# Optimization experiments

Hardware: AMD Instinct MI355X
Metric: run time of the kernel (lower is better)

Reference implementation:

```python
import jax
import jax.numpy as jnp
from jax import lax
import numpy as np

D_MODEL = 1024
BATCH = 8
SEQ = 2048
DEPTH = 1
DEC_BATCH = 16
DEC_SEQ = 32
PAST_LEN = 1024

CHUNK = 64
A_HEADS = 8
A_HEAD_DIM = 64
A_WIDTH = A_HEADS * A_HEAD_DIM
BAND_CHUNKS = 8
MAX_REL = 128
B_HEADS = 4
B_HEAD_DIM = 128
B_WIDTH = B_HEADS * B_HEAD_DIM
CONV_W = 4
IN_WIDTH = 3 * A_WIDTH + 4 * B_WIDTH + 2 * B_HEADS + 2 * D_MODEL
MEM_TOKENS = 256
X_HEADS = 4
X_HEAD_DIM = D_MODEL // X_HEADS
PEER_HEADS = 8
N_KEYS = 128
N_EXPERTS = N_KEYS * N_KEYS
PEER_TOPK = 16
PEER_QDIM = 256
PEER_HALF = PEER_QDIM // 2
PEER_BLOCK = 128
EPS = 1e-6


def rms_norm(x, g):
    xf = x.astype(jnp.float32)
    r = lax.rsqrt(jnp.mean(xf * xf, axis=-1, keepdims=True) + EPS)
    return (xf * r).astype(x.dtype) * g.astype(x.dtype)


def _split_in(z):
    sizes = [A_WIDTH] * 3 + [B_WIDTH] * 4 + [2 * B_HEADS, D_MODEL, D_MODEL]
    bounds = [int(b) for b in np.cumsum(sizes)[:-1]]
    return jnp.split(z, bounds, axis=-1)


def _rel_bias(rel_bias, q_pos, k_pos):
    rel = jnp.clip(q_pos[..., :, None] - k_pos[..., None, :], -MAX_REL, MAX_REL) + MAX_REL
    return rel_bias[:, rel].astype(jnp.float32)


def band_attention_prompt(q, k, v, rel_bias):
    bsz, t, h, dh = q.shape
    nc = t // CHUNK
    width = (BAND_CHUNKS + 1) * CHUNK
    pad = BAND_CHUNKS * CHUNK
    kp = jnp.pad(k, ((0, 0), (pad, 0), (0, 0), (0, 0)))
    vp = jnp.pad(v, ((0, 0), (pad, 0), (0, 0), (0, 0)))
    band = jnp.arange(nc)[:, None] * CHUNK + jnp.arange(width)[None, :]
    kb = kp[:, band]
    vb = vp[:, band]
    q_pos = jnp.arange(nc)[:, None] * CHUNK + jnp.arange(CHUNK)[None, :]
    k_pos = band - pad
    s = jnp.einsum('bcqhd,bckhd->bhcqk', q.reshape(bsz, nc, CHUNK, h, dh), kb).astype(jnp.float32)
    s = s * (dh ** -0.5) + _rel_bias(rel_bias, q_pos, k_pos)[None]
    s = jnp.where((k_pos >= 0)[None, None, :, None, :], s, -jnp.inf)
    p = jax.nn.softmax(s, axis=-1).astype(v.dtype)
    o = jnp.einsum('bhcqk,bckhd->bcqhd', p, vb)
    return o.reshape(bsz, t, h * dh)


def band_attention_cached(q, k, v, k_prev, v_prev, rel_bias):
    bsz, s_len, h, dh = q.shape
    past = k_prev.shape[1]
    kk = jnp.concatenate([k_prev, k], axis=1)
    vv = jnp.concatenate([v_prev, v], axis=1)
    q_pos = past + jnp.arange(s_len)
    k_pos = jnp.arange(past + s_len)
    s = jnp.einsum('bqhd,bkhd->bhqk', q, kk).astype(jnp.float32)
    s = s * (dh ** -0.5) + _rel_bias(rel_bias, q_pos, k_pos)[None]
    p = jax.nn.softmax(s, axis=-1).astype(v.dtype)
    o = jnp.einsum('bhqk,bkhd->bqhd', p, vv)
    return o.reshape(bsz, s_len, h * dh)


def causal_conv(u, prev, w, b):
    t = u.shape[1]
    up = jnp.concatenate([prev, u], axis=1)
    out = b + sum(up[:, j:j + t] * w[j] for j in range(CONV_W))
    return out, up[:, up.shape[1] - (CONV_W - 1):]


def mlstm_chunk(C0, n0, m0, q, k, v, ig, lf):
    L = q.shape[1]
    b = jnp.cumsum(lf, axis=1)
    dm = b[:, :, None, :] - b[:, None, :, :] + ig[:, None, :, :]
    causal = jnp.tril(jnp.ones((L, L), dtype=bool))
    dm = jnp.where(causal[None, :, :, None], dm, -jnp.inf)
    inter = b + m0[:, None, :]
    m = jnp.maximum(dm.max(axis=2), inter)
    w_intra = jnp.exp(dm - m[:, :, None, :])
    w_inter = jnp.exp(inter - m)
    a = jnp.einsum('bthd,bshd->btsh', q, k) * w_intra
    num = jnp.einsum('btsh,bshd->bthd', a, v) + w_inter[..., None] * jnp.einsum('bthk,bhkv->bthv', q, C0)
    den = a.sum(axis=2) + w_inter * jnp.einsum('bthk,bhk->bth', q, n0)
    h = num / jnp.maximum(jnp.abs(den), jnp.exp(-m))[..., None]
    bl = b[:, -1]
    wk = bl[:, None, :] - b + ig
    ml = jnp.maximum(bl + m0, wk.max(axis=1))
    a0 = jnp.exp(bl + m0 - ml)
    ws = jnp.exp(wk - ml[:, None, :])
    C = a0[..., None, None] * C0 + jnp.einsum('bsh,bshk,bshv->bhkv', ws, k, v)
    n = a0[..., None] * n0 + jnp.einsum('bsh,bshk->bhk', ws, k)
    return h, (C, n, ml)


def mlstm_prompt(q, k, v, ig, lf):
    bsz, t, h, d = q.shape
    nc = t // CHUNK

    def to_blocks(a):
        return jnp.moveaxis(a.reshape((bsz, nc, CHUNK) + a.shape[2:]), 1, 0)

    init = (jnp.zeros((bsz, h, d, d), jnp.float32), jnp.zeros((bsz, h, d), jnp.float32),
            jnp.zeros((bsz, h), jnp.float32))

    def step(carry, xs):
        out, carry = mlstm_chunk(*carry, *xs)
        return carry, out

    carry, hs = lax.scan(step, init, (to_blocks(q), to_blocks(k), to_blocks(v), to_blocks(ig), to_blocks(lf)))
    return jnp.moveaxis(hs, 0, 1).reshape(bsz, t, h, d), carry


def memory_kv(mem, g_mem, w_mk, w_mv):
    bsz, m, _ = mem.shape
    mn = rms_norm(mem, g_mem)
    return ((mn @ w_mk).reshape(bsz, m, X_HEADS, X_HEAD_DIM),
            (mn @ w_mv).reshape(bsz, m, X_HEADS, X_HEAD_DIM))


def cross_attention(h, mem_k, mem_v, w_cq, w_co):
    bsz, t, _ = h.shape
    q = (h @ w_cq).reshape(bsz, t, X_HEADS, X_HEAD_DIM)
    s = jnp.einsum('bthd,bmhd->bhtm', q, mem_k).astype(jnp.float32) * (X_HEAD_DIM ** -0.5)
    p = jax.nn.softmax(s, axis=-1).astype(mem_v.dtype)
    o = jnp.einsum('bhtm,bmhd->bthd', p, mem_v).reshape(bsz, t, D_MODEL)
    return o @ w_co


def peer_ffn(h, w_pq, sub_keys, peer_u, peer_v):
    bsz, t, d = h.shape
    xf = h.reshape(bsz * t, d)
    n = xf.shape[0]
    nb = -(-n // PEER_BLOCK)
    xf = jnp.pad(xf, ((0, nb * PEER_BLOCK - n), (0, 0)))

    def block(xb):
        p = xb.shape[0]
        q = (xb @ w_pq).reshape(p, PEER_HEADS, 2, PEER_HALF)
        s = jnp.einsum('phcd,hckd->phck', q, sub_keys)
        sv, si = lax.top_k(s, PEER_TOPK)
        cand = sv[:, :, 0, :, None] + sv[:, :, 1, None, :]
        cidx = si[:, :, 0, :, None] * N_KEYS + si[:, :, 1, None, :]
        cv, ci = lax.top_k(cand.reshape(p, PEER_HEADS, PEER_TOPK * PEER_TOPK), PEER_TOPK)
        eidx = jnp.take_along_axis(cidx.reshape(p, PEER_HEADS, PEER_TOPK * PEER_TOPK), ci, axis=-1)
        g = jax.nn.softmax(cv.astype(jnp.float32), axis=-1).astype(xb.dtype)
        act = jax.nn.gelu(jnp.einsum('phkd,pd->phk', peer_u[eidx], xb), approximate=False)
        return jnp.einsum('phk,phkd->pd', g * act, peer_v[eidx])

    out = lax.map(block, xf.reshape(nb, PEER_BLOCK, d))
    return out.reshape(nb * PEER_BLOCK, d)[:n].reshape(bsz, t, d)


def _layer(x, mem_k, mem_v, a_k_prev, a_v_prev, conv_prev, C0, n0, m0,
           g_mix, w_in, conv_w, conv_b, b_if, g_head, rel_bias, w_a_up, w_b_up, w_out,
           g_cross, w_cq, w_co, g_ffn, w_pq, sub_keys, peer_u, peer_v):
    first = a_k_prev is None
    bsz, t, _ = x.shape
    f32 = jnp.float32
    h = rms_norm(x, g_mix)
    qa, ka, va, qb, kb, vb, ob, if_pre, ga, gb = _split_in(h @ w_in)
    qa = qa.reshape(bsz, t, A_HEADS, A_HEAD_DIM)
    ka = ka.reshape(bsz, t, A_HEADS, A_HEAD_DIM)
    va = va.reshape(bsz, t, A_HEADS, A_HEAD_DIM)
    if first:
        out_a = band_attention_prompt(qa, ka, va, rel_bias)
        keep = min(BAND_CHUNKS * CHUNK, t)
        new_ak, new_av = ka[:, t - keep:], va[:, t - keep:]
        conv_prev = jnp.zeros((bsz, CONV_W - 1, 2 * B_WIDTH), x.dtype)
    else:
        out_a = band_attention_cached(qa, ka, va, a_k_prev, a_v_prev, rel_bias)
        new_ak, new_av = ka, va
    qk_b, new_conv = causal_conv(jnp.concatenate([qb, kb], axis=-1), conv_prev, conv_w, conv_b)
    qb, kb = jnp.split(jax.nn.silu(qk_b), 2, axis=-1)
    qb = qb.reshape(bsz, t, B_HEADS, B_HEAD_DIM).astype(f32)
    kb = kb.reshape(bsz, t, B_HEADS, B_HEAD_DIM).astype(f32) * (B_HEAD_DIM ** -0.5)
    vb = vb.reshape(bsz, t, B_HEADS, B_HEAD_DIM).astype(f32)
    gates = (if_pre + b_if).astype(f32)
    ig = gates[..., :B_HEADS]
    lf = jax.nn.log_sigmoid(gates[..., B_HEADS:])
    if first:
        hb, (C, n, m) = mlstm_prompt(qb, kb, vb, ig, lf)
    else:
        hb, (C, n, m) = mlstm_chunk(C0.astype(f32), n0.astype(f32), m0.astype(f32), qb, kb, vb, ig, lf)
    hb = rms_norm(hb, g_head.reshape(B_HEADS, B_HEAD_DIM).astype(f32)).astype(x.dtype)
    hb = jax.nn.sigmoid(ob) * hb.reshape(bsz, t, B_WIDTH)
    mixed = jax.nn.sigmoid(ga) * (out_a @ w_a_up) + jax.nn.sigmoid(gb) * (hb @ w_b_up)
    x = x + mixed @ w_out
    x = x + cross_attention(rms_norm(x, g_cross), mem_k, mem_v, w_cq, w_co)
    x = x + peer_ffn(rms_norm(x, g_ffn), w_pq, sub_keys, peer_u, peer_v)
    return x, (new_ak, new_av, new_conv, C.astype(x.dtype), n.astype(x.dtype), m.astype(x.dtype))


def setup_inputs(seed: int = 0) -> dict:
    key = jax.random.key(seed)
    ks = iter(jax.random.split(key, 40))
    f32 = jnp.float32

    def nrm(shape, scale):
        return jax.random.normal(next(ks), shape, f32) * scale

    def gain(shape):
        return 1.0 + nrm(shape, 0.02)

    a_cache = min(BAND_CHUNKS * CHUNK, PAST_LEN)
    b_if = jnp.concatenate([nrm((DEPTH, B_HEADS), 0.1),
                            jnp.linspace(3.0, 6.0, B_HEADS, dtype=f32)[None] + nrm((DEPTH, B_HEADS), 0.1)], axis=-1)
    return {
        'x_prompt': nrm((BATCH, SEQ, D_MODEL), 1.0),
        'x_sample': nrm((DEC_BATCH, DEC_SEQ, D_MODEL), 1.0),
        'mem_prompt': nrm((BATCH, MEM_TOKENS, D_MODEL), 1.0),
        'cache_a_k': nrm((DEPTH, DEC_BATCH, a_cache, A_HEADS, A_HEAD_DIM), 1.0),
        'cache_a_v': nrm((DEPTH, DEC_BATCH, a_cache, A_HEADS, A_HEAD_DIM), 1.0),
        'state_b_conv': nrm((DEPTH, DEC_BATCH, CONV_W - 1, 2 * B_WIDTH), 1.0),
        'state_b_C': nrm((DEPTH, DEC_BATCH, B_HEADS, B_HEAD_DIM, B_HEAD_DIM), 0.1),
        'state_b_n': nrm((DEPTH, DEC_BATCH, B_HEADS, B_HEAD_DIM), 0.1),
        'state_b_m': nrm((DEPTH, DEC_BATCH, B_HEADS), 0.5),
        'cache_mem_k': nrm((DEPTH, DEC_BATCH, MEM_TOKENS, X_HEADS, X_HEAD_DIM), 1.0),
        'cache_mem_v': nrm((DEPTH, DEC_BATCH, MEM_TOKENS, X_HEADS, X_HEAD_DIM), 1.0),
        'g_mix': gain((DEPTH, D_MODEL)),
        'w_in': nrm((DEPTH, D_MODEL, IN_WIDTH), D_MODEL ** -0.5),
        'conv_w': nrm((DEPTH, CONV_W, 2 * B_WIDTH), 0.5),
        'conv_b': nrm((DEPTH, 2 * B_WIDTH), 0.02),
        'b_if': b_if,
# ... rest of the reference not shown
```

## Files before the change

### kernel.hip

```cpp
#include <hip/hip_runtime.h>
#include <hip/hip_cooperative_groups.h>
#include <cstdio>
#include <cstring>
namespace cg = cooperative_groups;

#ifndef COOP
#define COOP 1
#endif

typedef unsigned short u16;
typedef unsigned int u32;
typedef __attribute__((ext_vector_type(8))) short bf16x8;
typedef __attribute__((ext_vector_type(4))) float f32x4;
#define MFMA(a, b, c) __builtin_amdgcn_mfma_f32_16x16x32_bf16(a, b, c, 0, 0, 0)

constexpr int NT = 16896;
constexpr int NP = 16384;
constexpr int ZLD = 3712;
constexpr int NPHASE = 16;
constexpr int HLD = 1152;
constexpr int WLD5 = 640;
constexpr int PQLD = 2176;
constexpr int VLD = 17024;

// ... 90 lines not shown
__device__ __forceinline__ u32 row16_umax(u32 v) {
  v = umax2(v, dppu<0xB1>(v)); v = umax2(v, dppu<0x4E>(v)); v = umax2(v, dppu<0x141>(v)); v = umax2(v, dppu<0x140>(v));
  return v;
}
__device__ __forceinline__ float wave_sum(float v) {
  v = row16_sum(v);
  v += __shfl_xor(v, 16);
  v += __shfl_xor(v, 32);
  return v;
}
__device__ __forceinline__ u32 ordk(float f) {
  u32 u = __float_as_uint(f);
  return u ^ ((u32)((int)u >> 31) | 0x80000000u);
}
__device__ __forceinline__ float unordk(u32 k) { return __uint_as_float(k ^ ((~(u32)((int)k >> 31)) | 0x80000000u)); }
__device__ __forceinline__ float sigmoidf_(float x) { return __builtin_amdgcn_rcpf(1.f + __expf(-x)); }
__device__ __forceinline__ uint4 zero4() { return make_uint4(0, 0, 0, 0); }

__device__ __forceinline__ void transpose_tile(const float* __restrict__ src, int src_ld, int k0, int c0, int col_lim,
                               u16* __restrict__ dst, int dst_ld, int dst_r0, float* tile) {
  const int tid = threadIdx.x, c = tid & 63, r4 = tid >> 6;
  {
    float tv[16];
    const int cc0 = c < col_lim ? c : 0;
#pragma unroll
    for (int i = 0; i < 16; i++) tv[i] = src[(size_t)(k0 + r4 + 4 * i) * src_ld + c0 + cc0];
#pragma unroll
    for (int i = 0; i < 16; i++) tile[(r4 + 4 * i) * 65 + c] = (c < col_lim) ? tv[i] : 0.f;
  }
  __syncthreads();
#pragma unroll 4
  for (int i = 0; i < 16; i++) {
    int cc = r4 + 4 * i;
    dst[(size_t)(dst_r0 + cc) * dst_ld + k0 + c] = f2bf(tile[c * 65 + cc]);
  }
  __syncthreads();
}

__device__ __forceinline__ void rms_row_to_bf16(const float* __restrict__ src, const float* __restrict__ g,
                                                u16* __restrict__ dst, int lane) {
  float4 v[4];
  float ss = 0.f;
#pragma unroll
  for (int i = 0; i < 4; i++) {
    v[i] = ((const float4*)src)[lane + 64 * i];
    ss += v[i].x * v[i].x + v[i].y * v[i].y + v[i].z * v[i].z + v[i].w * v[i].w;
  }
  ss = wave_sum(ss);
  float r = rsqrtf(ss * (1.f / 1024.f) + 1e-6f);
#pragma unroll
  for (int i = 0; i < 4; i++) {
    float4 gg = ((const float4*)g)[lane + 64 * i];
    uint2 o;
    o.x = pack2(v[i].x * r * gg.x, v[i].y * r * gg.y);
    o.y = pack2(v[i].z * r * gg.z, v[i].w * r * gg.w);
    ((uint2*)dst)[lane + 64 * i] = o;
  }
}

__device__ __forceinline__ void cvt_bf16(const float* __restrict__ src, u16* __restrict__ dst, size_t n) {
  size_t n8 = n >> 3;
  for (size_t i = (size_t)blockIdx.x * 256 + threadIdx.x; i < n8; i += (size_t)gridDim.x * 256) {
    float4 a = ((const float4*)src)[2 * i], b = ((const float4*)src)[2 * i + 1];
    uint4 o;
    o.x = pack2(a.x, a.y); o.y = pack2(a.z, a.w); o.z = pack2(b.x, b.y); o.w = pack2(b.z, b.w);
    ((uint4*)dst)[i] = o;
  }
}

__device__ __forceinline__ void cvt_fp8(const float* __restrict__ src, unsigned char* __restrict__ dst, size_t n, float scale) {
  size_t n16 = n >> 4;
  for (size_t i = (size_t)blockIdx.x * 256 + threadIdx.x; i < n16; i += (size_t)gridDim.x * 256) {
    const float4* sp = (const float4*)src + 4 * i;
    float4 a = sp[0], b = sp[1], c = sp[2], d = sp[3];
    int w0 = 0, w1 = 0, w2 = 0, w3 = 0;
    w0 = __builtin_amdgcn_cvt_pk_fp8_f32(a.x * scale, a.y * scale, w0, false);
    w0 = __builtin_amdgcn_cvt_pk_fp8_f32(a.z * scale, a.w * scale, w0, true);
    w1 = __builtin_amdgcn_cvt_pk_fp8_f32(b.x * scale, b.y * scale, w1, false);
    w1 = __builtin_amdgcn_cvt_pk_fp8_f32(b.z * scale, b.w * scale, w1, true);
    w2 = __builtin_amdgcn_cvt_pk_fp8_f32(c.x * scale, c.y * scale, w2, false);
    w2 = __builtin_amdgcn_cvt_pk_fp8_f32(c.z * scale, c.w * scale, w2, true);
    w3 = __builtin_amdgcn_cvt_pk_fp8_f32(d.x * scale, d.y * scale, w3, false);
    w3 = __builtin_amdgcn_cvt_pk_fp8_f32(d.z * scale, d.w * scale, w3, true);
    ((uint4*)dst)[i] = make_uint4((u32)w0, (u32)w1, (u32)w2, (u32)w3);
  }
}

__device__ __forceinline__ void phase_prep(const Params& p, char* smem) {
  float* tile = (float*)smem;
  char* ws = p.ws;
  if (blockIdx.x == 0 && threadIdx.x < 16) ((int*)(ws + OFF_CTR))[threadIdx.x] = 0;
  for (int j = blockIdx.x; j < 5536; j += gridDim.x) {
    if (j < 928) { int kt = j & 15, nt = j >> 4;
      transpose_tile(p.w_in, 5640, kt * 64, nt * 64, 3592 - nt * 64, (u16*)(ws + OFF_WT_IN), HLD, nt * 64, tile);
    } else if (j < 1440) { int q = j - 928; int kt = q & 15, nt = q >> 4;
      transpose_tile(p.w_in, 5640, kt * 64, 3592 + nt * 64, 64, (u16*)(ws + OFF_WT_IN), HLD, 3712 + nt * 64, tile);
    } else if (j < 1568) { int q = j - 1440; int kt = q & 7, nt = q >> 3;
      transpose_tile(p.w_a_up, 1024, kt * 64, nt * 64, 64, (u16*)(ws + OFF_WT_AUP), WLD5, nt * 64, tile);
    } else if (j < 1696) { int q = j - 1568; int kt = q & 7, nt = q >> 3;
      transpose_tile(p.w_b_up, 1024, kt * 64, nt * 64, 64, (u16*)(ws + OFF_WT_BUP), WLD5, nt * 64, tile);
    } else if (j < 1952) { int q = j - 1696; int kt = q & 15, nt = q >> 4;
      transpose_tile(p.w_out, 1024, kt * 64, nt * 64, 64, (u16*)(ws + OFF_WT_OUT), HLD, nt * 64, tile);
    } else if (j < 2208) { int q = j - 1952; int kt = q & 15, nt = q >> 4;
      transpose_tile(p.w_mk, 1024, kt * 64, nt * 64, 64, (u16*)(ws + OFF_WT_MKV), HLD, nt * 64, tile);
    } else if (j < 2464) { int q = j - 2208; int kt = q & 15, nt = q >> 4;
      transpose_tile(p.w_mv, 1024, kt * 64, nt * 64, 64, (u16*)(ws + OFF_WT_MKV), HLD, 1024 + nt * 64, tile);
    } else if (j < 2720) { int q = j - 2464; int kt = q & 15, nt = q >> 4;
      transpose_tile(p.w_cq, 1024, kt * 64, nt * 64, 64, (u16*)(ws + OFF_WT_CQ), HLD, nt * 64, tile);
    } else if (j < 2976) { int q = j - 2720; int kt = q & 15, nt = q >> 4;
      transpose_tile(p.w_co, 1024, kt * 64, nt * 64, 64, (u16*)(ws + OFF_WT_CO), HLD, nt * 64, tile);
    } else if (j < 3488) { int q = j - 2976; int kt = q & 15, nt = q >> 4;
      transpose_tile(p.w_pq, 2048, kt * 64, nt * 64, 64, (u16*)(ws + OFF_WT_PQ), HLD, nt * 64, tile);
    } else if (j < 4512) { int q = j - 3488; int kt = q & 7, nt = (q >> 3) & 7, sb = q >> 6;
      transpose_tile(p.cache_a_v + (size_t)sb * 512 * 512, 512, kt * 64, nt * 64, 64,
                     (u16*)(ws + OFF_VCT) + (size_t)sb * 512 * 512, 512, nt * 64, tile);
    } else { int q = j - 4512; int kt = q & 3, nt = (q >> 2) & 15, sb = q >> 6;
      transpose_tile(p.cache_mem_v + (size_t)sb * 256 * 1024, 1024, kt * 64, nt * 64, 64,
                     (u16*)(ws + OFF_MVT) + (size_t)(8 + sb) * 1024 * 256, 256, nt * 64, tile);
    }
  }
  const int lane = threadIdx.x & 63, gw = blockIdx.x * 4 + (threadIdx.x >> 6), nw = gridDim.x * 4;
  for (int r = gw; r < NT + 2048; r += nw) {
    if (r < NP) rms_row_to_bf16(p.x_prompt + (size_t)r * 1024, p.g_mix, (u16*)(ws + OFF_H) + (size_t)r * HLD, lane);
    else if (r < NT) rms_row_to_bf16(p.x_sample + (size_t)(r - NP) * 1024, p.g_mix, (u16*)(ws + OFF_H) + (size_t)r * HLD, lane);
    else rms_row_to_bf16(p.mem_prompt + (size_t)(r - NT) * 1024, p.g_mem, (u16*)(ws + OFF_MN) + (size_t)(r - NT) * HLD, lane);
  }
  cvt_bf16(p.cache_a_k, (u16*)(ws + OFF_KC), 16ull * 512 * 512);
  {
    u16* MKs = (u16*)(ws + OFF_MK) + 2048ull * HLD;
    for (size_t i = (size_t)blockIdx.x * 256 + threadIdx.x; i < 4096ull * 128; i += (size_t)gridDim.x * 256) {
      const size_t r = i >> 7, c8 = (i & 127) * 8;
      const float4 a = *(const float4*)(p.cache_mem_k + r * 1024 + c8), b = *(const float4*)(p.cache_mem_k + r * 1024 + c8 + 4);
      uint4 o;
      o.x = pack2(a.x, a.y); o.y = pack2(a.z, a.w); o.z = pack2(b.x, b.y); o.w = pack2(b.z, b.w);
      *(uint4*)(MKs + r * HLD + c8) = o;
    }
  }
  cvt_bf16(p.sub_keys, (u16*)(ws + OFF_SUBK), 262144);
}

__device__ __forceinline__ void lds_barrier() {
  asm volatile("s_waitcnt lgkmcnt(0)" ::: "memory");
  __builtin_amdgcn_s_barrier();
  asm volatile("" ::: "memory");
}

__device__ __forceinline__ void gemm_tile(const u16* __restrict__ A, int lda, const u16* __restrict__ Bt, int ldb, int K,
                                          int m0, int n0, u16* smem, f32x4 (&acc)[4][4]) {
  int tid = threadIdx.x;
  asm volatile("" : "+v"(tid));
  const int lane = tid & 63, wave = tid >> 6;
  const int wr = wave >> 1, wc = wave & 1, col = lane & 15, grp = lane >> 4;
  const int c4 = lane & 3, r1 = (lane >> 2) & 1, half = (lane >> 3) & 1, r2 = lane >> 4;
  const int lrow = wave * 8 + r2 * 2 + r1;
  char* As = (char*)smem;
  char* Bs = As + 2 * 16384;
  int wofs;
  {
    const int ob = (lrow & 15) * 64 + c4 * 16;
    wofs = ((lrow >> 4) * 2 + half) * 1024 + (ob ^ (((ob >> 9) & 1) << 5));
  }
  int rofs;
  {
    const int ob = col * 64 + grp * 16;
    rofs = ob ^ (((ob >> 9) & 1) << 5);
  }
  const int aofs = rofs + wr * 8192, bofs = rofs + wc * 8192;
// ... 738 lines not shown
  u16* VTs = KTs + 128 * 72;
  float* wsS = (float*)(VTs + 128 * 72);
  lds_barrier();
  if (wave == 0) {
    const u16* zg = Z + (size_t)(r0 + lane) * ZLD + 3584 + h;
    const u16 zi16 = zg[0], zf16 = zg[4];
    const float ig = bf2f(zi16) + p.b_if[h], zf = bf2f(zf16) + p.b_if[4 + h];
    const float lf = fminf(zf, 0.f) - log1pf(__expf(-fabsf(zf)));
    float b = lf;
#pragma unroll
    for (int o = 1; o < 64; o <<= 1) { float y = __shfl_up(b, o); if (lane >= o) b += y; }
    const float g = ig - b;
    float gm = g;
#pragma unroll
    for (int o = 32; o >= 1; o >>= 1) gm = fmaxf(gm, __shfl_xor(gm, o));
    wsS[lane] = __expf(g - gm);
    if (lane == 63) {
      float* sc = (float*)(p.ws + OFF_SCAL) + item * 4;
      sc[0] = b; sc[1] = gm;
    }
  }
  lds_barrier();
  uint4 kv[4], vv[4];
  const int s_ = tid & 63;
#pragma unroll
  for (int i = 0; i < 4; i++) {
    const int dk = (tid >> 6) + 4 * i;
    kv[i] = *(const uint4*)(QK + (size_t)(r0 + s_) * HLD + 512 + h * 128 + dk * 8);
    const int ci = tid + 256 * i;
    vv[i] = *(const uint4*)(VBT + (size_t)(h * 128 + (ci >> 3)) * VLD + r0 + (ci & 7) * 8);
  }
  const float wsv = wsS[s_];
#pragma unroll
  for (int i = 0; i < 4; i++) {
    const int dk = (tid >> 6) + 4 * i;
    const u32 w[4] = {kv[i].x, kv[i].y, kv[i].z, kv[i].w};
#pragma unroll
    for (int e = 0; e < 4; e++) {
      KTs[(dk * 8 + 2 * e) * 72 + s_] = f2bf(lo16(w[e]) * wsv);
      KTs[(dk * 8 + 2 * e + 1) * 72 + s_] = f2bf(hi16(w[e]) * wsv);
    }
    const int ci = tid + 256 * i;
    *(uint4*)(VTs + (ci >> 3) * 72 + (ci & 7) * 8) = vv[i];
  }
  lds_barrier();
  f32x4 acc[4][4];
  ACC_ZERO(acc);
#pragma unroll
  for (int ks = 0; ks < 2; ks++) {
    bf16x8 af[4], bq[4];
#pragma unroll
    for (int m = 0; m < 4; m++) af[m] = *(const bf16x8*)(VTs + (wr * 64 + m * 16 + col) * 72 + ks * 32 + grp * 8);
#pragma unroll
    for (int n = 0; n < 4; n++) bq[n] = *(const bf16x8*)(KTs + (wc * 64 + n * 16 + col) * 72 + ks * 32 + grp * 8);
#pragma unroll
    for (int m = 0; m < 4; m++)
#pragma unroll
      for (int n = 0; n < 4; n++) acc[m][n] = MFMA(af[m], bq[n], acc[m][n]);
  }
  if (tid < 128) {
    float a = 0.f;
#pragma unroll
    for (int s8 = 0; s8 < 8; s8++) {
      uint4 v = *(const uint4*)(KTs + tid * 72 + s8 * 8);
      a += lo16(v.x) + hi16(v.x) + lo16(v.y) + hi16(v.y) + lo16(v.z) + hi16(v.z) + lo16(v.w) + hi16(v.w);
    }
    ((float*)(p.ws + OFF_NBUF))[(size_t)item * 128 + tid] = a;
  }
  u16* D = (u16*)(p.ws + OFF_DELTA) + (size_t)item * 16384;
  epi_stage<false>(acc, T);
  EPI_CHUNKS(T, { *(uint4*)(D + r * 128 + c8) = v; })
}

__device__ __forceinline__ void mlstm_scan(const Params& p) {
  const int tid = threadIdx.x;
  float* SC = (float*)(p.ws + OFF_SCAL);
  for (int it = blockIdx.x; it < 256; it += gridDim.x) {
    const int bh = it >> 3, sl = it & 7;
    u16* D = (u16*)(p.ws + OFF_DELTA) + (size_t)bh * 32 * 16384 + sl * 2048 + tid * 8;
    float* NB = (float*)(p.ws + OFF_NBUF) + (size_t)bh * 32 * 128;
    float st[8], nst = 0.f, m0 = 0.f;
#pragma unroll
    for (int e = 0; e < 8; e++) st[e] = 0.f;
    const bool nrow = (sl == 0 && tid < 128);
    uint4 q0, q1, q2, q3;
    float n0 = 0.f, n1 = 0.f, n2 = 0.f, n3 = 0.f;
    float2 s0, s1, s2, s3;
#define SC_LOAD(K, Q, N, S)                                        \
  {                                                                \
    Q = *(const uint4*)(D + (size_t)(K) * 16384);                  \
    if (nrow) N = NB[(K) * 128 + tid];                             \
    S = *(const float2*)(SC + (bh * 32 + (K)) * 4);                \
  }
#define SC_STEP(C, Q, N, S)                                                                             \
  {                                                                                                     \
    uint4 o;                                                                                            \
    o.x = pack2(st[0], st[1]); o.y = pack2(st[2], st[3]); o.z = pack2(st[4], st[5]); o.w = pack2(st[6], st[7]); \
    const uint4 cur = Q; const float ncur = N; const float2 sc = S;                                     \
    *(uint4*)(D + (size_t)(C) * 16384) = o;                            \
    if (sl == 0) {                                                                                      \
      if (tid < 128) NB[(C) * 128 + tid] = nst;                                                         \
      if (tid == 0) SC[(bh * 32 + (C)) * 4 + 2] = m0;                                                   \
    }                                                                                                   \
    const float bl = sc.x, gm = sc.y;                                                                   \
    const float mx = fmaxf(m0, gm);                                                                     \
    const float al = __expf(m0 - mx), be = __expf(gm - mx);                                             \
    st[0] = al * st[0] + be * lo16(cur.x); st[1] = al * st[1] + be * hi16(cur.x);                       \
    st[2] = al * st[2] + be * lo16(cur.y); st[3] = al * st[3] + be * hi16(cur.y);                       \
    st[4] = al * st[4] + be * lo16(cur.z); st[5] = al * st[5] + be * hi16(cur.z);                       \
    st[6] = al * st[6] + be * lo16(cur.w); st[7] = al * st[7] + be * hi16(cur.w);                       \
    nst = al * nst + be * ncur;                                                                         \
    m0 = bl + mx;                                                                                       \
  }
    SC_LOAD(0, q0, n0, s0)
    SC_LOAD(1, q1, n1, s1)
    SC_LOAD(2, q2, n2, s2)
    SC_LOAD(3, q3, n3, s3)
#pragma unroll 1
    for (int c = 0; c < 32; c += 4) {
      SC_STEP(c, q0, n0, s0)
      if (c + 4 < 32) SC_LOAD(c + 4, q0, n0, s0)
      SC_STEP(c + 1, q1, n1, s1)
      if (c + 4 < 32) SC_LOAD(c + 5, q1, n1, s1)
      SC_STEP(c + 2, q2, n2, s2)
      if (c + 4 < 32) SC_LOAD(c + 6, q2, n2, s2)
      SC_STEP(c + 3, q3, n3, s3)
      if (c + 4 < 32) SC_LOAD(c + 7, q3, n3, s3)
    }
#undef SC_LOAD
#undef SC_STEP
    const int vd = sl * 16 + (tid >> 4), kd0 = (tid & 15) * 8;
    float* oc = p.out + O_PBC + (size_t)bh * 16384;
#pragma unroll
    for (int e = 0; e < 8; e++) oc[(kd0 + e) * 128 + vd] = st[e];
    if (sl == 0) {
      if (tid < 128) p.out[O_PBN + bh * 128 + tid] = nst;
      if (tid == 0) p.out[O_PBM + bh] = m0;
    }
  }
}

__device__ __forceinline__ void phase_mixers(const Params& p, char* smem, int* s_item) {
  char* ws = p.ws;
  u16* Z = (u16*)(ws + OFF_Z);
  const u16* VAT = (const u16*)(ws + OFF_VAT);
  const int tid = threadIdx.x;
  {
    const size_t gs = (size_t)gridDim.x * 256, g0 = (size_t)blockIdx.x * 256 + tid;
    for (size_t i = g0; i < 2097152; i += gs) {
      int f = i & 511; int r = (i >> 9) & 511; int b = i >> 18;
      p.out[O_PAK + i] = bf2f(Z[(size_t)(b * 2048 + 1536 + r) * ZLD + 512 + f]);
    }
    for (size_t i = g0; i < 2097152; i += gs) {
      int r = i & 511; int f = (i >> 9) & 511; int b = i >> 18;
      p.out[O_PAV + ((size_t)(b * 512 + r) * 512 + f)] = bf2f(VAT[(size_t)f * VLD + b * 2048 + 1536 + r]);
    }
    for (size_t i = g0; i < 262144; i += gs) {
      int f = i & 511; int r = i >> 9;
      p.out[O_SAK + i] = bf2f(Z[(size_t)(NP + r) * ZLD + 512 + f]);
    }
    for (size_t i = g0; i < 262144; i += gs) {
      int r = i & 511; int f = i >> 9;
      p.out[O_SAV + (size_t)r * 512 + f] = bf2f(VAT[(size_t)f * VLD + NP + r]);
    }
    for (size_t i = g0; i < 24576; i += gs) {
      int c = i & 1023; int j = (i >> 10) % 3; int b = i / 3072;
      p.out[O_PBCONV + i] = bf2f(Z[(size_t)(b * 2048 + 2045 + j) * ZLD + 1536 + c]);
    }
    for (size_t i = g0; i < 49152; i += gs) {
      int c = i & 1023; int j = (i >> 10) % 3; int sb = i / 3072;
      p.out[O_SBCONV + i] = bf2f(Z[(size_t)(NP + sb * 32 + 29 + j) * ZLD + 1536 + c]);
    }
  }
  int* ctr = (int*)(ws + OFF_CTR);
  const int total = 1088 + 2048 + 128;
  for (;;) {
    __syncthreads();
    if (tid == 0) *s_item = atomicAdd(ctr, 1);
    __syncthreads();
    const int it = __builtin_amdgcn_readfirstlane(*s_item);
    if (it >= total) break;
    if (it < 1024) {
      mlstm_delta_item(p, it, smem);
    } else if (it < 1088) {
      mlstm_item<0>(p, it - 1024, smem);
    } else if (it < 1088 + 2048) {
      const int q = it - 1088;
      const int h = q & 7, c = (q >> 3) & 31, b = q >> 8;
      const int nb = c < 8 ? c : 8;
      u16* Qp = Z + (size_t)(b * 2048 + c * 64) * ZLD + h * 64;
      auto tf = [=](int j) {
        const int cc = c - nb + j;
        AttnTile T;
        T.k = Z + (size_t)(b * 2048 + cc * 64) * ZLD + 512 + h * 64; T.ldk = ZLD;
        T.vt = VAT + (size_t)(h * 64) * VLD + b * 2048 + cc * 64; T.ldvt = VLD;
        T.nvalid = 64; T.kpos0 = cc * 64;
        return T;
      };
      attn_item<64>(Qp, ZLD, 64, Qp, ZLD, nb + 1, tf, p.rel_bias + h * 257, c * 64, 0.125f, smem);
    } else {
      const int q = it - 1088 - 2048;
      const int h = q & 7, sb = q >> 3;
      const u16* KC = (const u16*)(ws + OFF_KC);
      const u16* VCT = (const u16*)(ws + OFF_VCT);
      u16* Qp = Z + (size_t)(NP + sb * 32) * ZLD + h * 64;
      auto tf = [=](int j) {
        AttnTile T;
        if (j < 8) {
          T.k = KC + (size_t)(sb * 512 + j * 64) * 512 + h * 64; T.ldk = 512;
          T.vt = VCT + (size_t)(sb * 512 + h * 64) * 512 + j * 64; T.ldvt = 512;
          T.nvalid = 64; T.kpos0 = j * 64;
        } else {
          T.k = Z + (size_t)(NP + sb * 32) * ZLD + 512 + h * 64; T.ldk = ZLD;
          T.vt = VAT + (size_t)(h * 64) * VLD + NP + sb * 32; T.ldvt = VLD;
          T.nvalid = 32; T.kpos0 = 512;
        }
        return T;
      };
      attn_item<64>(Qp, ZLD, 32, Qp, ZLD, 9, tf, p.rel_bias + h * 257, 512, 0.125f, smem);
    }
  }
}

__device__ __forceinline__ void phase_mlstm_out(const Params& p, char* smem) {
  for (int it = blockIdx.x; it < 1024; it += gridDim.x) mlstm_item<1>(p, it, smem);
}

__device__ __forceinline__ void phase_mixed(const Params& p, char* smem) {
  char* ws = p.ws;
  const u16* Z = (const u16*)(ws + OFF_Z);
  const u16* G = (const u16*)p.out;
  u16* Hm = (u16*)(ws + OFF_H);
  const int xcd = blockIdx.x & 7, slot = blockIdx.x >> 3, nslots = gridDim.x >> 3;
#pragma unroll 1
  for (int j = slot;; j += nslots) {
    int mt, nt;
    if (!sched_tile(132, 8, xcd, j, mt, nt)) break;
    const int m0 = mt * 128, n0 = nt * 128;
    f32x4 acc[4][4];
    ACC_ZERO(acc);
    gemm_tile(Z, ZLD, (const u16*)(ws + OFF_WT_AUP), WLD5, 512, m0, n0, (u16*)smem, acc);
    {
      u16* T = (u16*)smem;
      epi_stage<false>(acc, T);
      EPI_CHUNKS(T, {
        const int row = m0 + r;
        const uint4 g = *(const uint4*)(G + (size_t)row * 2048 + ((n0 + (row & 15) * 128) & 2047) + c8);
        uint4 o;
        o.x = pack2(lo16(v.x) * sigmoidf_(lo16(g.x)), hi16(v.x) * sigmoidf_(hi16(g.x)));
        o.y = pack2(lo16(v.y) * sigmoidf_(lo16(g.y)), hi16(v.y) * sigmoidf_(hi16(g.y)));
        o.z = pack2(lo16(v.z) * sigmoidf_(lo16(g.z)), hi16(v.z) * sigmoidf_(hi16(g.z)));
        o.w = pack2(lo16(v.w) * sigmoidf_(lo16(g.w)), hi16(v.w) * sigmoidf_(hi16(g.w)));
        *(uint4*)(Hm + (size_t)row * HLD + n0 + c8) = o;
      })
    }
  }
#pragma unroll 1
  for (int j = slot;; j += nslots) {
    int mt, nt;
    if (!sched_tile(132, 8, xcd, j, mt, nt)) break;
    const int m0 = mt * 128, n0 = nt * 128;
    f32x4 acc[4][4];
    ACC_ZERO(acc);
    gemm_tile(Z + 2560, ZLD, (const u16*)(ws + OFF_WT_BUP), WLD5, 512, m0, n0, (u16*)smem, acc);
    {
      u16* T = (u16*)smem;
      epi_stage<false>(acc, T);
      EPI_CHUNKS(T, {
        const int row = m0 + r;
        const uint4 g = *(const uint4*)(G + (size_t)row * 2048 + ((1024 + n0 + (row & 15) * 128) & 2047) + c8);
        const uint4 hp = *(const uint4*)(Hm + (size_t)row * HLD + n0 + c8);
        uint4 o;
        o.x = pack2(lo16(hp.x) + lo16(v.x) * sigmoidf_(lo16(g.x)), hi16(hp.x) + hi16(v.x) * sigmoidf_(hi16(g.x)));
        o.y = pack2(lo16(hp.y) + lo16(v.y) * sigmoidf_(lo16(g.y)), hi16(hp.y) + hi16(v.y) * sigmoidf_(hi16(g.y)));
        o.z = pack2(lo16(hp.z) + lo16(v.z) * sigmoidf_(lo16(g.z)), hi16(hp.z) + hi16(v.z) * sigmoidf_(hi16(g.z)));
        o.w = pack2(lo16(hp.w) + lo16(v.w) * sigmoidf_(lo16(g.w)), hi16(hp.w) + hi16(v.w) * sigmoidf_(hi16(g.w)));
        *(uint4*)(Hm + (size_t)row * HLD + n0 + c8) = o;
      })
    }
  }
  cvt_fp8(p.peer_u, (unsigned char*)(ws + OFF_PU), 16384ull * 1024, 64.f);
  cvt_fp8(p.peer_v, (unsigned char*)(ws + OFF_PV), 16384ull * 1024, 16.f);
}

__device__ __forceinline__ void phase_gemm_generic(const Params& p, char* smem, const u16* A, const u16* Bt, int ntn, int mode, u16* dst,
                                   int ldd) {
  float* y = p.out;
  const int xcd = blockIdx.x & 7, slot = blockIdx.x >> 3, nslots = gridDim.x >> 3;
#pragma unroll 1
  for (int j = slot;; j += nslots) {
    int mt, nt;
    if (!sched_tile(132, ntn, xcd, j, mt, nt)) break;
    const int m0 = mt * 128, n0 = nt * 128;
    f32x4 acc[4][4];
    ACC_ZERO(acc);
    gemm_tile(A, HLD, Bt, HLD, 1024, m0, n0, (u16*)smem, acc);
    if (mode == 0 || mode == 1) {
      const float* xin = (mode == 1) ? y : (m0 < NP ? p.x_prompt : p.x_sample - (size_t)NP * 1024);
      _Pragma("unroll") for (int mh = 0; mh < 2; mh++) {
        float xv[2][4][4];
        EPI_LOOP(acc, m0, n0, {
          if ((m >> 1) == mh) { _Pragma("unroll") for (int j = 0; j < 4; j++) xv[m & 1][n][j] = xin[(size_t)(row + j) * 1024 + colg]; }
        })
        EPI_LOOP(acc, m0, n0, {
          if ((m >> 1) == mh) { _Pragma("unroll") for (int j = 0; j < 4; j++) y[(size_t)(row + j) * 1024 + colg] = xv[m & 1][n][j] + v[j]; }
        })
      }
    } else {
      u16* T = (u16*)smem;
      epi_stage<false>(acc, T);
      EPI_CHUNKS(T, { *(uint4*)(dst + (size_t)(m0 + r) * ldd + n0 + c8) = v; })
    }
  }
}

__device__ __forceinline__ void phase_norm(const Params& p, const float* g) {
  const int lane = threadIdx.x & 63, gw = blockIdx.x * 4 + (threadIdx.x >> 6), nw = gridDim.x * 4;
  for (int r = gw; r < NT; r += nw)
    rms_row_to_bf16(p.out + (size_t)r * 1024, g, (u16*)(p.ws + OFF_H) + (size_t)r * HLD, lane);
}

__device__ __forceinline__ void phase_cross(const Params& p, char* smem) {
  char* ws = p.ws;
  u16* QC = (u16*)(ws + OFF_QC);
  const u16* MK = (const u16*)(ws + OFF_MK);
  const u16* MVT = (const u16*)(ws + OFF_MVT);
  for (int it = blockIdx.x; it < 1024 + 64; it += gridDim.x) {
    int bb, tile, h, row0, qv;
    if (it < 1024) { h = it & 3; tile = (it >> 2) & 31; bb = it >> 7; row0 = bb * 2048 + tile * 64; qv = 64; }
    else { int q = it - 1024; h = q & 3; bb = 8 + (q >> 2); row0 = NP + (bb - 8) * 32; qv = 32; }
    u16* Qp = QC + (size_t)row0 * HLD + h * 256;
    auto tf = [=](int j) {
      AttnTile T;
      T.k = MK + (size_t)(bb * 256 + j * 64) * HLD + h * 256; T.ldk = HLD;
      T.vt = MVT + ((size_t)bb * 1024 + h * 256) * 256 + j * 64; T.ldvt = 256;
      T.nvalid = 64; T.kpos0 = 0;
      return T;
    };
    attn_item<256>(Qp, HLD, qv, Qp, HLD, 4, tf, nullptr, 0, 0.0625f, smem);
  }
}

__constant__ unsigned char STAIR[64] = {
    0x00, 0x01, 0x02, 0x03, 0x04, 0x05, 0x06, 0x07, 0x08, 0x09, 0x0A, 0x0B, 0x0C, 0x0D, 0x0E, 0x0F,
    0x10, 0x11, 0x12, 0x13, 0x14, 0x15, 0x16, 0x17,
    0x20, 0x21, 0x22, 0x23, 0x24,
    0x30, 0x31, 0x32, 0x33,
    0x40, 0x41, 0x42,
    0x50, 0x51, 0x60, 0x61, 0x70, 0x71,
    0x80, 0x90, 0xA0, 0xB0, 0xC0, 0xD0, 0xE0, 0xF0,
    0xFF, 0xFF, 0xFF, 0xFF, 0xFF, 0xFF, 0xFF, 0xFF, 0xFF, 0xFF, 0xFF, 0xFF, 0xFF, 0xFF};

#define INS16(L, x)                                                        \
  _Pragma("unroll") for (int _q = 0; _q < 16; _q++) {                       \
    const u32 _hi = umax2(L[_q], x);                                        \
    x = L[_q] < x ? L[_q] : x;                                              \
    L[_q] = _hi;                                                            \
  }
__device__ __forceinline__ void phase_route(const Params& p, char* smem) {
  char* ws = p.ws;
  const u16* PQ = (const u16*)(ws + OFF_PQ);
  const u16* SUBK = (const u16*)(ws + OFF_SUBK);
  float2* ROUTE = (float2*)(ws + OFF_ROUTE);
  int tid = threadIdx.x;
  asm volatile("" : "+v"(tid));
// ... 93 lines not shown
#pragma unroll
      for (int b = 0; b < 8; b++) {
        int c = 0;
#pragma unroll
        for (int k = 0; k < 16; k++) c += ((eidx[k] >> 11) == b) ? 1 : 0;
        cntS[(token * 8 + head) * 8 + b] = c;
      }
    }
    __syncthreads();
    if (tid < 128) {
      const int token = tid >> 3, head = tid & 7;
      int base[8];
      {
        int run = 0;
#pragma unroll
        for (int b = 0; b < 8; b++) {
          int mine = 0, tot = 0;
#pragma unroll
          for (int hh = 0; hh < 8; hh++) {
            const int c = cntS[(token * 8 + hh) * 8 + b];
            mine += (hh < head) ? c : 0;
            tot += c;
          }
          base[b] = run + mine;
          run += tot;
        }
      }
      float2* ro = ROUTE + (size_t)(tok0 + token) * 128;
#pragma unroll
      for (int k = 0; k < 16; k++) {
        const int bk = eidx[k] >> 11;
        int pos = 0;
#pragma unroll
        for (int b = 0; b < 8; b++) pos += (bk == b) ? base[b] : 0;
#pragma unroll
        for (int k2 = 0; k2 < 16; k2++)
          if (k2 < k) pos += ((eidx[k2] >> 11) == bk) ? 1 : 0;
        ro[pos] = make_float2(gate[k], __int_as_float(eidx[k]));
      }
    }
  }
}
#undef INS16

__device__ __forceinline__ void unpack8(uint4 w, float* f) {
  f[0] = lo16(w.x); f[1] = hi16(w.x); f[2] = lo16(w.y); f[3] = hi16(w.y);
  f[4] = lo16(w.z); f[5] = hi16(w.z); f[6] = lo16(w.w); f[7] = hi16(w.w);
}

__device__ __forceinline__ void unpack_fp8x16(uint4 w, float* f) {
  typedef float f2_ __attribute__((ext_vector_type(2)));
  f2_ t;
  t = __builtin_amdgcn_cvt_pk_f32_fp8((int)w.x, false); f[0] = t.x; f[1] = t.y;
  t = __builtin_amdgcn_cvt_pk_f32_fp8((int)w.x, true); f[2] = t.x; f[3] = t.y;
  t = __builtin_amdgcn_cvt_pk_f32_fp8((int)w.y, false); f[4] = t.x; f[5] = t.y;
  t = __builtin_amdgcn_cvt_pk_f32_fp8((int)w.y, true); f[6] = t.x; f[7] = t.y;
  t = __builtin_amdgcn_cvt_pk_f32_fp8((int)w.z, false); f[8] = t.x; f[9] = t.y;
  t = __builtin_amdgcn_cvt_pk_f32_fp8((int)w.z, true); f[10] = t.x; f[11] = t.y;
  t = __builtin_amdgcn_cvt_pk_f32_fp8((int)w.w, false); f[12] = t.x; f[13] = t.y;
  t = __builtin_amdgcn_cvt_pk_f32_fp8((int)w.w, true); f[14] = t.x; f[15] = t.y;
}

__device__ __forceinline__ void phase_peer(const Params& p) {
  char* ws = p.ws;
  const unsigned char* PU = (const unsigned char*)(ws + OFF_PU);
  const unsigned char* PV = (const unsigned char*)(ws + OFF_PV);
  const u16* Hf = (const u16*)(ws + OFF_H);
  const float2* ROUTE = (const float2*)(ws + OFF_ROUTE);
  const int lane = threadIdx.x & 63;
  const int gw = blockIdx.x * 4 + (threadIdx.x >> 6), nw = gridDim.x * 4;
#pragma unroll 1
  for (int tk = gw; tk < NT; tk += nw) {
    float xf[16], o[16];
    unpack8(*(const uint4*)(Hf + (size_t)tk * HLD + lane * 16), xf);
    unpack8(*(const uint4*)(Hf + (size_t)tk * HLD + lane * 16 + 8), xf + 8);
#pragma unroll
    for (int j = 0; j < 16; j++) o[j] = 0.f;
    const float2* rt = ROUTE + (size_t)tk * 128;
    float2 rA[4], rB[4];
    uint4 uA[4], vA[4], uB[4], vB[4];
#define PLOAD(R, U, V, E)                                                        \
  _Pragma("unroll") for (int q = 0; q < 4; q++) {                                \
    R[q] = rt[(E) + q];                                                          \
    const size_t off = (size_t)__float_as_int(R[q].y) * 1024 + lane * 16;        \
    U[q] = *(const uint4*)(PU + off);                                            \
    V[q] = *(const uint4*)(PV + off);                                            \
  }
#define PCOMP(R, U, V)                                                           \
  _Pragma("unroll") for (int q = 0; q < 4; q++) {                                \
    float uf[16];                                                                \
    unpack_fp8x16(U[q], uf);                                                     \
    float d = 0.f;                                                               \
    _Pragma("unroll") for (int j = 0; j < 16; j++) d += uf[j] * xf[j];           \
    d = wave_sum(d) * (1.f / 64.f);                                              \
    const float act = 0.5f * d * (1.f + erff(d * 0.70710678118654752f));         \
    const float cf = R[q].x * act * (1.f / 16.f);                                \
    float vf[16];                                                                \
    unpack_fp8x16(V[q], vf);                                                     \
    _Pragma("unroll") for (int j = 0; j < 16; j++) o[j] += cf * vf[j];           \
  }
    PLOAD(rA, uA, vA, 0)
#pragma unroll 1
    for (int e = 0; e < 128; e += 8) {
      PLOAD(rB, uB, vB, e + 4)
      PCOMP(rA, uA, vA)
      if (e + 8 < 128) { PLOAD(rA, uA, vA, e + 8) }
      PCOMP(rB, uB, vB)
    }
#undef PLOAD
#undef PCOMP
    float* yr = p.out + (size_t)tk * 1024 + lane * 16;
    float4 x0 = *(const float4*)(yr), x1 = *(const float4*)(yr + 4), x2 = *(const float4*)(yr + 8), x3 = *(const float4*)(yr + 12);
    o[0] += x0.x; o[1] += x0.y; o[2] += x0.z; o[3] += x0.w; o[4] += x1.x; o[5] += x1.y; o[6] += x1.z; o[7] += x1.w;
    o[8] += x2.x; o[9] += x2.y; o[10] += x2.z; o[11] += x2.w; o[12] += x3.x; o[13] += x3.y; o[14] += x3.z; o[15] += x3.w;
    float ss = 0.f;
#pragma unroll
    for (int j = 0; j < 16; j++) ss += o[j] * o[j];
    ss = wave_sum(ss);
    const float rr = rsqrtf(ss * (1.f / 1024.f) + 1e-6f);
    const float* gf = p.g_final + lane * 16;
    float4 g0 = *(const float4*)(gf), g1 = *(const float4*)(gf + 4), g2 = *(const float4*)(gf + 8), g3 = *(const float4*)(gf + 12);
    *(float4*)(yr) = make_float4(o[0] * rr * g0.x, o[1] * rr * g0.y, o[2] * rr * g0.z, o[3] * rr * g0.w);
    *(float4*)(yr + 4) = make_float4(o[4] * rr * g1.x, o[5] * rr * g1.y, o[6] * rr * g1.z, o[7] * rr * g1.w);
    *(float4*)(yr + 8) = make_float4(o[8] * rr * g2.x, o[9] * rr * g2.y, o[10] * rr * g2.z, o[11] * rr * g2.w);
    *(float4*)(yr + 12) = make_float4(o[12] * rr * g3.x, o[13] * rr * g3.y, o[14] * rr * g3.z, o[15] * rr * g3.w);
  }
}

#define XB_TMO      128
#define XB_XCNT(j)  (256  + 64 * (j))
#define XB_XSUB(j)  (1280 + 64 * (j))
#define XB_XGEN(j)  (2304 + 64 * (j))
#define XB_TOP      3328
#define XB_TOPGEN   3392
#define XCD_BAR_WORDS 3456
#define XB_SPIN_CAP (1u << 18)
#define LAS __attribute__((address_space(3)))
__device__ __forceinline__ unsigned xb_ld(unsigned* p) { return __hip_atomic_load(p, __ATOMIC_RELAXED, __HIP_MEMORY_SCOPE_AGENT); }
__device__ __forceinline__ unsigned xb_add(unsigned* p, unsigned v) { return __hip_atomic_fetch_add(p, v, __ATOMIC_RELAXED, __HIP_MEMORY_SCOPE_AGENT); }
__device__ __forceinline__ unsigned xb_xcc_id() { return (unsigned)__builtin_amdgcn_s_getreg((3 << 11) | 20) & 0xFu; }
#define XB_SPIN(cond, bar) do { unsigned _sp = 0; while (cond) { __builtin_amdgcn_s_sleep(1); \
    if ((++_sp & 255u) == 0u) { if (xb_ld(&(bar)[XB_TMO])) break; if (_sp > XB_SPIN_CAP) { atomicAdd(&(bar)[XB_TMO], 1u); break; } } } } while (0)
struct XcdBarrier { unsigned* bar; unsigned x; volatile LAS unsigned* st; };
__device__ __forceinline__ XcdBarrier xcd_barrier_post(unsigned* bar, volatile LAS unsigned* st) {
  XcdBarrier b; b.bar = bar; b.x = xb_xcc_id(); b.st = st;
  if (threadIdx.x == 0) (void)xb_add(&bar[XB_XCNT(b.x)], 1u);
  return b;
}
__device__ __forceinline__ void xcd_barrier_complete(unsigned* bar, unsigned x, unsigned& nloc, unsigned& nx) {
  const unsigned G = gridDim.x * gridDim.y * gridDim.z;
  unsigned sum, cnt, mine, sp = 0u;
  for (;;) {
    sum = 0u; cnt = 0u; mine = 0u;
#pragma unroll
    for (unsigned j = 0; j < 16; ++j) { const unsigned c = xb_ld(&bar[XB_XCNT(j)]); sum += c; cnt += (c > 0u) ? 1u : 0u; mine = (j == x) ? c : mine; }
    if (sum == G) break;
    __builtin_amdgcn_s_sleep(1);
    if ((++sp & 255u) == 0u) { if (xb_ld(&bar[XB_TMO])) break; if (sp > XB_SPIN_CAP) { atomicAdd(&bar[XB_TMO], 1u); break; } }
  }
  nloc = mine > 0u ? mine : 1u; nx = cnt > 0u ? cnt : 1u;
}
__device__ __forceinline__ void xcd_barrier(unsigned* bbar, unsigned bx, volatile LAS unsigned* bst) {
  asm volatile("s_waitcnt vmcnt(0)" ::: "memory");
  __syncthreads();
  if (threadIdx.x == 0) {
    unsigned* bar = bbar;
    __builtin_amdgcn_s_waitcnt(0);
    unsigned nloc = bst[0], nx = bst[1];
    if (nloc == 0u) { xcd_barrier_complete(bar, bx, nloc, nx); bst[0] = nloc; bst[1] = nx; }
// ... 109 lines not shown
```

Baseline: 1.827 ms.

## Interleave PEER fp8 u/v rows and simplify mLSTM scan prefetch

The fp8 copies of peer_u and peer_v are now stored interleaved: each expert's u row and v row share one 2048-byte slot in the PU buffer. The PEER gather then reads both from one contiguous region, aiming to improve DRAM page and cache-line locality for the random expert lookups. The mLSTM chunk scan also replaces its 4-deep software prefetch with a 1-deep prefetch. That lowers register pressure but may expose more load latency. The interleaved layout assumes the PU workspace region is large enough to hold both matrices, which the old OFF_PV region used to provide separately.

```diff
diff --git a/kernel.hip b/kernel.hip
--- a/kernel.hip
+++ b/kernel.hip
@@ -196,7 +196,7 @@
     w2 = __builtin_amdgcn_cvt_pk_fp8_f32(c.z * scale, c.w * scale, w2, true);
     w3 = __builtin_amdgcn_cvt_pk_fp8_f32(d.x * scale, d.y * scale, w3, false);
     w3 = __builtin_amdgcn_cvt_pk_fp8_f32(d.z * scale, d.w * scale, w3, true);
-    ((uint4*)dst)[i] = make_uint4((u32)w0, (u32)w1, (u32)w2, (u32)w3);
+    *(uint4*)(dst + (i >> 6) * 2048 + (i & 63) * 16) = make_uint4((u32)w0, (u32)w1, (u32)w2, (u32)w3);
   }
 }
 
@@ -1101,53 +1101,35 @@
     float st[8], nst = 0.f, m0 = 0.f;
 #pragma unroll
     for (int e = 0; e < 8; e++) st[e] = 0.f;
-    const bool nrow = (sl == 0 && tid < 128);
-    uint4 q0, q1, q2, q3;
-    float n0 = 0.f, n1 = 0.f, n2 = 0.f, n3 = 0.f;
-    float2 s0, s1, s2, s3;
-#define SC_LOAD(K, Q, N, S)                                        \
-  {                                                                \
-    Q = *(const uint4*)(D + (size_t)(K) * 16384);                  \
-    if (nrow) N = NB[(K) * 128 + tid];                             \
-    S = *(const float2*)(SC + (bh * 32 + (K)) * 4);                \
-  }
-#define SC_STEP(C, Q, N, S)                                                                             \
-  {                                                                                                     \
-    uint4 o;                                                                                            \
-    o.x = pack2(st[0], st[1]); o.y = pack2(st[2], st[3]); o.z = pack2(st[4], st[5]); o.w = pack2(st[6], st[7]); \
-    const uint4 cur = Q; const float ncur = N; const float2 sc = S;                                     \
-    *(uint4*)(D + (size_t)(C) * 16384) = o;                            \
-    if (sl == 0) {                                                                                      \
-      if (tid < 128) NB[(C) * 128 + tid] = nst;                                                         \
-      if (tid == 0) SC[(bh * 32 + (C)) * 4 + 2] = m0;                                                   \
-    }                                                                                                   \
-    const float bl = sc.x, gm = sc.y;                                                                   \
-    const float mx = fmaxf(m0, gm);                                                                     \
-    const float al = __expf(m0 - mx), be = __expf(gm - mx);                                             \
-    st[0] = al * st[0] + be * lo16(cur.x); st[1] = al * st[1] + be * hi16(cur.x);                       \
-    st[2] = al * st[2] + be * lo16(cur.y); st[3] = al * st[3] + be * hi16(cur.y);                       \
-    st[4] = al * st[4] + be * lo16(cur.z); st[5] = al * st[5] + be * hi16(cur.z);                       \
-    st[6] = al * st[6] + be * lo16(cur.w); st[7] = al * st[7] + be * hi16(cur.w);                       \
-    nst = al * nst + be * ncur;                                                                         \
-    m0 = bl + mx;                                                                                       \
-  }
-    SC_LOAD(0, q0, n0, s0)
-    SC_LOAD(1, q1, n1, s1)
-    SC_LOAD(2, q2, n2, s2)
-    SC_LOAD(3, q3, n3, s3)
+    uint4 cur = *(const uint4*)D;
+    float ncur = (sl == 0 && tid < 128) ? NB[tid] : 0.f;
+    float2 sc = *(const float2*)(SC + (bh * 32) * 4);
 #pragma unroll 1
-    for (int c = 0; c < 32; c += 4) {
-      SC_STEP(c, q0, n0, s0)
-      if (c + 4 < 32) SC_LOAD(c + 4, q0, n0, s0)
-      SC_STEP(c + 1, q1, n1, s1)
-      if (c + 4 < 32) SC_LOAD(c + 5, q1, n1, s1)
-      SC_STEP(c + 2, q2, n2, s2)
-      if (c + 4 < 32) SC_LOAD(c + 6, q2, n2, s2)
-      SC_STEP(c + 3, q3, n3, s3)
-      if (c + 4 < 32) SC_LOAD(c + 7, q3, n3, s3)
-    }
-#undef SC_LOAD
-#undef SC_STEP
+    for (int c = 0; c < 32; c++) {
+      uint4 nxt = cur; float nnxt = ncur; float2 scn = sc;
+      if (c + 1 < 32) {
+        nxt = *(const uint4*)(D + (size_t)(c + 1) * 16384);
+        if (sl == 0 && tid < 128) nnxt = NB[(c + 1) * 128 + tid];
+        scn = *(const float2*)(SC + (bh * 32 + c + 1) * 4);
+      }
+      uint4 o;
+      o.x = pack2(st[0], st[1]); o.y = pack2(st[2], st[3]); o.z = pack2(st[4], st[5]); o.w = pack2(st[6], st[7]);
+      *(uint4*)(D + (size_t)c * 16384) = o;
+      if (sl == 0) {
+        if (tid < 128) NB[c * 128 + tid] = nst;
+        if (tid == 0) SC[(bh * 32 + c) * 4 + 2] = m0;
+      }
+      const float bl = sc.x, gm = sc.y;
+      const float mx = fmaxf(m0, gm);
+      const float al = __expf(m0 - mx), be = __expf(gm - mx);
+      st[0] = al * st[0] + be * lo16(cur.x); st[1] = al * st[1] + be * hi16(cur.x);
+      st[2] = al * st[2] + be * lo16(cur.y); st[3] = al * st[3] + be * hi16(cur.y);
+      st[4] = al * st[4] + be * lo16(cur.z); st[5] = al * st[5] + be * hi16(cur.z);
+      st[6] = al * st[6] + be * lo16(cur.w); st[7] = al * st[7] + be * hi16(cur.w);
+      nst = al * nst + be * ncur;
+      m0 = bl + mx;
+      cur = nxt; ncur = nnxt; sc = scn;
+    }
     const int vd = sl * 16 + (tid >> 4), kd0 = (tid & 15) * 8;
     float* oc = p.out + O_PBC + (size_t)bh * 16384;
 #pragma unroll
@@ -1299,7 +1281,7 @@
     }
   }
   cvt_fp8(p.peer_u, (unsigned char*)(ws + OFF_PU), 16384ull * 1024, 64.f);
-  cvt_fp8(p.peer_v, (unsigned char*)(ws + OFF_PV), 16384ull * 1024, 16.f);
+  cvt_fp8(p.peer_v, (unsigned char*)(ws + OFF_PU) + 1024, 16384ull * 1024, 16.f);
 }
 
 __device__ __forceinline__ void phase_gemm_generic(const Params& p, char* smem, const u16* A, const u16* Bt, int ntn, int mode, u16* dst,
@@ -1559,9 +1541,9 @@
 #define PLOAD(R, U, V, E)                                                        \
   _Pragma("unroll") for (int q = 0; q < 4; q++) {                                \
     R[q] = rt[(E) + q];                                                          \
-    const size_t off = (size_t)__float_as_int(R[q].y) * 1024 + lane * 16;        \
+    const size_t off = (size_t)__float_as_int(R[q].y) * 2048 + lane * 16;        \
     U[q] = *(const uint4*)(PU + off);                                            \
-    V[q] = *(const uint4*)(PV + off);                                            \
+    V[q] = *(const uint4*)(PU + off + 1024);                                     \
   }
 #define PCOMP(R, U, V)                                                           \
   _Pragma("unroll") for (int q = 0; q < 4; q++) {                                \
```

After: 1.805 ms. Within noise of the previous version (-1.2%).
